# Kernel tuning notes

Hardware: AMD Instinct MI355X
Metric: run time of the kernel (lower is better)

The kernel has to match this reference:

```python
"""Two-layer hybrid bidirectional encoder trunk (parallel head groups: differential attention + multi-head latent attention, then SwiGLU FFN), applied with the same weights to two request batches.

Inputs:  x_prompt (BATCH, SEQ, D_MODEL), x_sample (DEC_BATCH, DEC_SEQ, D_MODEL), plus per-layer weights stacked over DEPTH.
Outputs: (y_prompt (BATCH, SEQ, D_MODEL), y_sample (DEC_BATCH, DEC_SEQ, D_MODEL)).
"""
import math
import jax, jax.numpy as jnp
from jax import lax

D_MODEL = 1024
BATCH = 16
SEQ = 2048
DEPTH = 2
DEC_BATCH = 32
DEC_SEQ = 2048

DIFF_HEADS = 4
DIFF_DH = 64
DIFF_DV = 2 * DIFF_DH
DIFF_WIDTH = DIFF_HEADS * DIFF_DV
MLA_HEADS = 4
MLA_NOPE = 128
MLA_ROPE = 64
MLA_V = 128
Q_LORA = 256
KV_LORA = 128
MLA_WIDTH = MLA_HEADS * MLA_V
MIX_WIDTH = DIFF_WIDTH + MLA_WIDTH
IN_COLS = 3 * DIFF_WIDTH + Q_LORA + KV_LORA + MLA_ROPE
D_FF = ((8 * D_MODEL + 3 * 256 - 1) // (3 * 256)) * 256
ROPE_THETA = 10000.0
Q_BLOCK = 128
EPS = 1e-6


def _rms(x, g):
    xf = x.astype(jnp.float32)
    y = xf * lax.rsqrt(jnp.mean(xf * xf, axis=-1, keepdims=True) + EPS)
    return (y * g.astype(jnp.float32)).astype(x.dtype)


def _rope(x, pos):
    d = x.shape[-1]
    half = d // 2
    inv = 1.0 / (ROPE_THETA ** (jnp.arange(half, dtype=jnp.float32) * 2.0 / d))
    ang = pos.astype(jnp.float32)[:, None] * inv[None, :]
    cos = jnp.cos(ang)[None, :, None, :]
    sin = jnp.sin(ang)[None, :, None, :]
    xf = x.astype(jnp.float32)
    x1, x2 = xf[..., :half], xf[..., half:]
    out = jnp.concatenate([x1 * cos - x2 * sin, x2 * cos + x1 * sin], axis=-1)
    return out.astype(x.dtype)


def _to_blocks(t):
    b, s = t.shape[:2]
    return t.reshape((b, s // Q_BLOCK, Q_BLOCK) + t.shape[2:]).swapaxes(0, 1)


def _from_blocks(t):
    nb, b, qb = t.shape[:3]
    return t.swapaxes(0, 1).reshape((b, nb * qb) + t.shape[3:])


def _diff_attention(q, k, v, lam, subln_g, lam_init):
    b, s = q.shape[:2]
    q = q.reshape(b, s, DIFF_HEADS, 2, DIFF_DH)
    k = k.reshape(b, s, DIFF_HEADS, 2, DIFF_DH)
    scale = DIFF_DH ** -0.5

    def blk(qb):
        sc = jnp.einsum('bqhcd,bkhcd->bhcqk', qb, k).astype(jnp.float32) * scale
        p = jax.nn.softmax(sc, axis=-1)
        a = p[:, :, 0] - lam * p[:, :, 1]
        return jnp.einsum('bhqk,bkhe->bqhe', a.astype(v.dtype), v)

    o = _from_blocks(lax.map(blk, _to_blocks(q)))
    o = _rms(o, subln_g) * (1.0 - lam_init)
    return o.reshape(b, s, DIFF_WIDTH)


def _mla_attention(q_nope, q_pe, k_nope, k_pe, v):
    b, s = q_nope.shape[:2]
    scale = (MLA_NOPE + MLA_ROPE) ** -0.5

    def blk(qs):
        qn, qp = qs
        sc = (jnp.einsum('bqhd,bkhd->bhqk', qn, k_nope)
              + jnp.einsum('bqhr,bkr->bhqk', qp, k_pe)).astype(jnp.float32) * scale
        p = jax.nn.softmax(sc, axis=-1)
        return jnp.einsum('bhqk,bkhd->bqhd', p.astype(v.dtype), v)

    o = _from_blocks(lax.map(blk, (_to_blocks(q_nope), _to_blocks(q_pe))))
    return o.reshape(b, s, MLA_WIDTH)


def _layer(x, pos, l, attn_norm, w_in, lam_q1, lam_k1, lam_q2, lam_k2, diff_subln,
           q_a_norm, w_q_b, kv_a_norm, w_kv_b, w_o, ffn_norm, w_gate, w_up, w_down):
    b, s, _ = x.shape
    h = _rms(x, attn_norm[l])
    z = h @ w_in[l]
    o1 = DIFF_WIDTH
    o2 = o1 + DIFF_WIDTH
    o3 = o2 + DIFF_WIDTH
    o4 = o3 + Q_LORA
    o5 = o4 + KV_LORA
    dq = _rope(z[..., :o1].reshape(b, s, 2 * DIFF_HEADS, DIFF_DH), pos)
    dk = _rope(z[..., o1:o2].reshape(b, s, 2 * DIFF_HEADS, DIFF_DH), pos)
    dv = z[..., o2:o3].reshape(b, s, DIFF_HEADS, DIFF_DV)
    c_q = z[..., o3:o4]
    c_kv = z[..., o4:o5]
    k_pe = z[..., o5:]

    lam_init = 0.8 - 0.6 * math.exp(-0.3 * l)
    lam = (jnp.exp(jnp.sum(lam_q1[l].astype(jnp.float32) * lam_k1[l].astype(jnp.float32)))
           - jnp.exp(jnp.sum(lam_q2[l].astype(jnp.float32) * lam_k2[l].astype(jnp.float32)))
           + lam_init)
    y_diff = _diff_attention(dq, dk, dv, lam, diff_subln[l], lam_init)

    qh = (_rms(c_q, q_a_norm[l]) @ w_q_b[l]).reshape(b, s, MLA_HEADS, MLA_NOPE + MLA_ROPE)
    q_nope = qh[..., :MLA_NOPE]
    q_pe = _rope(qh[..., MLA_NOPE:], pos)
    kvh = (_rms(c_kv, kv_a_norm[l]) @ w_kv_b[l]).reshape(b, s, MLA_HEADS, MLA_NOPE + MLA_V)
    k_nope = kvh[..., :MLA_NOPE]
    v = kvh[..., MLA_NOPE:]
    k_pe = _rope(k_pe[:, :, None, :], pos)[:, :, 0, :]
    y_mla = _mla_attention(q_nope, q_pe, k_nope, k_pe, v)

    x = x + jnp.concatenate([y_diff, y_mla], axis=-1) @ w_o[l]

    h = _rms(x, ffn_norm[l])
    x = x + (jax.nn.silu(h @ w_gate[l]) * (h @ w_up[l])) @ w_down[l]
    return x


def _trunk(x, attn_norm, w_in, lam_q1, lam_k1, lam_q2, lam_k2, diff_subln,
           q_a_norm, w_q_b, kv_a_norm, w_kv_b, w_o, ffn_norm, w_gate, w_up, w_down, final_norm):
    pos = jnp.arange(x.shape[1], dtype=jnp.int32)
    for l in range(DEPTH):
        x = _layer(x, pos, l, attn_norm, w_in, lam_q1, lam_k1, lam_q2, lam_k2, diff_subln,
                   q_a_norm, w_q_b, kv_a_norm, w_kv_b, w_o, ffn_norm, w_gate, w_up, w_down)
    return _rms(x, final_norm)


def setup_inputs(seed: int = 0) -> dict:
    key = jax.random.key(seed)
    ks = jax.random.split(key, 20)
    f32 = jnp.float32

    def w(k, shape, fan_in):
        return jax.random.normal(k, shape, f32) * (fan_in ** -0.5)

    def gain(k, shape):
        return 1.0 + 0.05 * jax.random.normal(k, shape, f32)

    return {
        "x_prompt": jax.random.normal(ks[0], (BATCH, SEQ, D_MODEL), f32),
        "x_sample": jax.random.normal(ks[1], (DEC_BATCH, DEC_SEQ, D_MODEL), f32),
        "attn_norm": gain(ks[2], (DEPTH, D_MODEL)),
        "w_in": w(ks[3], (DEPTH, D_MODEL, IN_COLS), D_MODEL),
        "lam_q1": 0.1 * jax.random.normal(ks[4], (DEPTH, DIFF_DH), f32),
        "lam_k1": 0.1 * jax.random.normal(ks[5], (DEPTH, DIFF_DH), f32),
        "lam_q2": 0.1 * jax.random.normal(ks[6], (DEPTH, DIFF_DH), f32),
        "lam_k2": 0.1 * jax.random.normal(ks[7], (DEPTH, DIFF_DH), f32),
        "diff_subln": gain(ks[8], (DEPTH, DIFF_DV)),
        "q_a_norm": gain(ks[9], (DEPTH, Q_LORA)),
        "w_q_b": w(ks[10], (DEPTH, Q_LORA, MLA_HEADS * (MLA_NOPE + MLA_ROPE)), Q_LORA),
        "kv_a_norm": gain(ks[11], (DEPTH, KV_LORA)),
        "w_kv_b": w(ks[12], (DEPTH, KV_LORA, MLA_HEADS * (MLA_NOPE + MLA_V)), KV_LORA),
        "w_o": w(ks[13], (DEPTH, MIX_WIDTH, D_MODEL), MIX_WIDTH),
        "ffn_norm": gain(ks[14], (DEPTH, D_MODEL)),
        "w_gate": w(ks[15], (DEPTH, D_MODEL, D_FF), D_MODEL),
        "w_up": w(ks[16], (DEPTH, D_MODEL, D_FF), D_MODEL),
        "w_down": w(ks[17], (DEPTH, D_FF, D_MODEL), D_FF),
        "final_norm": gain(ks[18], (D_MODEL,)),
    }


def reference(x_prompt, x_sample, attn_norm, w_in, lam_q1, lam_k1, lam_q2, lam_k2, diff_subln,
              q_a_norm, w_q_b, kv_a_norm, w_kv_b, w_o, ffn_norm, w_gate, w_up, w_down, final_norm):
    y_prompt = _trunk(x_prompt, attn_norm, w_in, lam_q1, lam_k1, lam_q2, lam_k2, diff_subln,
                      q_a_norm, w_q_b, kv_a_norm, w_kv_b, w_o, ffn_norm, w_gate, w_up, w_down, final_norm)
    y_sample = _trunk(x_sample, attn_norm, w_in, lam_q1, lam_k1, lam_q2, lam_k2, diff_subln,
                      q_a_norm, w_q_b, kv_a_norm, w_kv_b, w_o, ffn_norm, w_gate, w_up, w_down, final_norm)
    return (y_prompt, y_sample)
```

## Files before the change

### kernel.hip

```cpp
#include <hip/hip_runtime.h>
#include <hip/hip_cooperative_groups.h>
#include <cstdio>
#include <cstdint>
namespace cg = cooperative_groups;
#ifndef PG8_SP2
#define PG8_SP2 true
#endif
#ifndef PG8_ALIGN
#define PG8_ALIGN true
#endif
__device__ __forceinline__ int ltid() { int t = threadIdx.x; asm volatile("" : "+v"(t)); return t; }
namespace pg8 {
#define PG8_LAS __attribute__((address_space(3)))
typedef unsigned short bf16_t;
typedef short bf16x8 __attribute__((ext_vector_type(8)));
typedef float f32x4 __attribute__((ext_vector_type(4)));
typedef unsigned u32x4 __attribute__((ext_vector_type(4)));
constexpr int BM = 256, BK = 64, HALF = 128, HTB = HALF * BK * 2  , STAGE_BYTES = 8 * HTB, NXCD = 8, WGM = 8;

__host__ __device__ __forceinline__ int lds_byte(int r, int c) { const int st = (r >> 4) * 2 + (c >> 5), rr = r & 15, cc = c & 31, ob = rr * 64 + cc * 2; return st * 1024 + (ob ^ (((ob >> 9) & 1) << 5)); }
__host__ __device__ __forceinline__ void stage_rc(int b, int& R, int& C) { const int st = b / 1024, sb = b % 1024, swz = sb ^ (((sb >> 9) & 1) << 5); R = (st >> 1) * 16 + swz / 64; C = (st & 1) * 32 + (swz % 64) / 2; }
__host__ __device__ __forceinline__ int perm32(int rho) { const int n = rho >> 4, i = rho & 15; return 8 * (i >> 2) + 4 * n + (i & 3); }

struct Unit { int pm, pn; };
// ... 369 lines not shown
#define TK(j_) ((((j_) + rot) & (SEQ / KVBLK - 1)) * KVBLK)
constexpr int v_rd_off(int d0, int ks, int half) { return d0 * 512 + ks * 4096 + half * 2048; }
template <int OFF> __device__ __forceinline__ s16x4 tr_read(int vb) {
    s16x4 r; asm volatile("ds_read_b64_tr_b16 %0, %1 offset:%2" : "=&v"(r) : "v"(vb), "i"(OFF) : "memory"); return r;
}
struct VFrag { s16x4 l0, h0, l1, h1, l2, h2, l3, h3; };
template <int D0> __device__ __forceinline__ void v_reads(VFrag& f, int vb) {
    f.l0 = tr_read<v_rd_off(D0, 0, 0)>(vb); f.h0 = tr_read<v_rd_off(D0, 0, 1)>(vb); f.l1 = tr_read<v_rd_off(D0, 1, 0)>(vb); f.h1 = tr_read<v_rd_off(D0, 1, 1)>(vb);
    f.l2 = tr_read<v_rd_off(D0, 2, 0)>(vb); f.h2 = tr_read<v_rd_off(D0, 2, 1)>(vb); f.l3 = tr_read<v_rd_off(D0, 3, 0)>(vb); f.h3 = tr_read<v_rd_off(D0, 3, 1)>(vb);
}
__device__ __forceinline__ void pv_mma(f32x16& od, const VFrag& f, bf16x8 pa0, bf16x8 pa1, bf16x8 pa2, bf16x8 pa3) {
#define PK(L, H) (bf16x8){L[0], L[1], L[2], L[3], H[0], H[1], H[2], H[3]}
    od = __builtin_amdgcn_mfma_f32_32x32x16_bf16(pa0, PK(f.l0, f.h0), od, 0, 0, 0);
    od = __builtin_amdgcn_mfma_f32_32x32x16_bf16(pa1, PK(f.l1, f.h1), od, 0, 0, 0);
    od = __builtin_amdgcn_mfma_f32_32x32x16_bf16(pa2, PK(f.l2, f.h2), od, 0, 0, 0);
    od = __builtin_amdgcn_mfma_f32_32x32x16_bf16(pa3, PK(f.l3, f.h3), od, 0, 0, 0);
#undef PK
}
__device__ __forceinline__ void pv_d0(f32x16* o, int vb, bf16x8 pa0, bf16x8 pa1, bf16x8 pa2, bf16x8 pa3) {
    VFrag fa, fb;
    v_reads<0>(fa, vb); v_reads<1>(fb, vb);
    asm volatile("s_waitcnt lgkmcnt(8)" ::: "memory"); SBAR(); pv_mma(o[0], fa, pa0, pa1, pa2, pa3);
    v_reads<2>(fa, vb);
    asm volatile("s_waitcnt lgkmcnt(8)" ::: "memory"); SBAR(); pv_mma(o[1], fb, pa0, pa1, pa2, pa3);
    v_reads<3>(fb, vb);
    asm volatile("s_waitcnt lgkmcnt(8)" ::: "memory"); SBAR(); pv_mma(o[2], fa, pa0, pa1, pa2, pa3);
    asm volatile("s_waitcnt lgkmcnt(0)" ::: "memory"); SBAR(); pv_mma(o[3], fb, pa0, pa1, pa2, pa3);
}

template <int D0> __device__ __forceinline__ void pv_one_s(f32x16& od, int vb, bf16x8 pa0, bf16x8 pa1, bf16x8 pa2, bf16x8 pa3) {
    VFrag f; v_reads<D0>(f, vb);
    asm volatile("s_waitcnt lgkmcnt(0)" ::: "memory"); SBAR();
    pv_mma(od, f, pa0, pa1, pa2, pa3);
}
template <bool DB> __device__ __forceinline__ void pv_sel(f32x16* o, int vb, bf16x8 pa0, bf16x8 pa1, bf16x8 pa2, bf16x8 pa3) {
    if constexpr (DB) pv_d0(o, vb, pa0, pa1, pa2, pa3);
    else { pv_one_s<0>(o[0], vb, pa0, pa1, pa2, pa3); pv_one_s<1>(o[1], vb, pa0, pa1, pa2, pa3); pv_one_s<2>(o[2], vb, pa0, pa1, pa2, pa3); pv_one_s<3>(o[3], vb, pa0, pa1, pa2, pa3); }
}

template <int DQK, int ldq, int ldk, int ldv, int VAR>
__device__ __forceinline__ void attn_core(const bf16_t* __restrict__ Qb, const bf16_t* __restrict__ Kh,
                                          const bf16_t* __restrict__ Vh, char* lds, f32x16 (&o)[4], float (&rli)[16], int rot) {
    constexpr int ND = DQK / 16, KROWB = DQK * 2, SHM_K = 64 * KROWB, NKC = DQK / 64, CPR = DQK / 8;
    const int tid = ltid(), wid = tid >> 6, lane = tid & 63, r32 = lane & 31, hi = lane >> 5;
    char* V_lds = lds + LDS_V; char* K_lds = lds + LDS_K;
    float* ws = (float*)(lds + LDS_WS) + wid * 64; float* li_l = ws; float* al_l = ws + 32;
    float m_reg = 0.f, l_reg = 0;
#pragma unroll
    for (int d = 0; d < 4; ++d) o[d] = f32x16{};
    bf16x8 qr[ND];
    const bf16_t* Qw = Qb + (size_t)(wid * 32 + r32) * ldq + hi * 8;
#pragma unroll
    for (int d0 = 0; d0 < ND; ++d0) qr[d0] = *reinterpret_cast<const bf16x8*>(Qw + d0 * 16);
    const int sr = tid >> 4, sc = (tid & 15) * 8, vst0 = v_st(sr, sc), vst1 = v_st(32 + sr, sc);
    int kg_off[NKC], kl_off[NKC];
#pragma unroll
    for (int i = 0; i < NKC; ++i) { const int cid = tid + 512 * i, kr = cid / CPR, kc = cid % CPR; kg_off[i] = kr * ldk + kc * 8; kl_off[i] = kr * KROWB + ((kc * 16) ^ (((kr >> 1) & 7) << 4)); }
    const int vb0 = (int)(uintptr_t)V_lds + v_rd_base(lane);
    bf16x8 vs0, vs1, ks[NKC];
#define SLOAD(k0) do { if constexpr (VAR == 4) break; vs0 = *reinterpret_cast<const bf16x8*>(&Vh[(size_t)((k0) + sr) * ldv + sc]); vs1 = *reinterpret_cast<const bf16x8*>(&Vh[(size_t)((k0) + 32 + sr) * ldv + sc]); \
    _Pragma("unroll") for (int i_ = 0; i_ < NKC; ++i_) ks[i_] = *reinterpret_cast<const bf16x8*>(&Kh[(size_t)(k0) * ldk + kg_off[i_]]); } while (0)
#define SWRITE(b) do { if constexpr (VAR == 4) break; *(bf16x8*)(V_lds + (b) * SHM_V + vst0) = vs0; *(bf16x8*)(V_lds + (b) * SHM_V + vst1) = vs1; \
    _Pragma("unroll") for (int i_ = 0; i_ < NKC; ++i_) *(bf16x8*)(K_lds + (b) * SHM_K + kl_off[i_]) = ks[i_]; } while (0)
#define SWAIT() asm volatile("s_waitcnt vmcnt(0)" ::: "memory")
#define RESC(a) do { if (__any((a) < 1.f)) { if (hi == 0) al_l[r32] = (a); asm volatile("s_waitcnt lgkmcnt(0)" ::: "memory"); \
    _Pragma("unroll") for (int d = 0; d < 4; ++d) _Pragma("unroll") for (int r = 0; r < 16; ++r) o[d][r] *= al_l[crow(r, hi)]; } } while (0)
    f32x16 pA0, pA1, pB0, pB1; float mnA, mnB, alA, alB; bf16x8 pa0, pa1, pa2, pa3; constexpr int NT = SEQ / KVBLK;
    __syncthreads();
    SLOAD(TK(0)); SWAIT(); SWRITE(0); __syncthreads();
    do { if constexpr (VAR != 3) qkt<DQK>(pA0, pA1, K_lds, qr, r32, hi, -m_reg); else { pA0 = f32x16{}; pA1 = f32x16{}; } } while (0); do { if constexpr (VAR != 1) partialSM(pA0, pA1, m_reg, mnA, alA, true); else { mnA = m_reg; alA = 1.f; } } while (0);
    SLOAD(TK(1));
    SWAIT(); SWRITE(1); __syncthreads();
#pragma unroll 1
    for (int j = 1; j + 1 < NT; j += 2) {
        SBAR(); do { if constexpr (VAR != 3) qkt<DQK>(pB0, pB1, K_lds + SHM_K, qr, r32, hi, -m_reg); else { pB0 = f32x16{}; pB1 = f32x16{}; } } while (0);
        do { if constexpr (VAR != 1) finishSM(pA0, pA1, alA, l_reg, pa0, pa1, pa2, pa3); else finishLite(pA0, pA1, pa0, pa1, pa2, pa3); } while (0); SBAR();
        SLOAD(TK(j + 1)); SBAR();
        do { if constexpr (VAR != 2) pv_d0(o, vb0, pa0, pa1, pa2, pa3); } while (0); do { if constexpr (VAR != 1) partialSM(pB0, pB1, m_reg, mnB, alB, false); else { mnB = m_reg; alB = 1.f; } } while (0);
        __syncthreads(); SWAIT(); SWRITE(0);
        RESC(alB); __syncthreads();
        SBAR(); do { if constexpr (VAR != 3) qkt<DQK>(pA0, pA1, K_lds, qr, r32, hi, -m_reg); else { pA0 = f32x16{}; pA1 = f32x16{}; } } while (0);
        do { if constexpr (VAR != 1) finishSM(pB0, pB1, alB, l_reg, pa0, pa1, pa2, pa3); else finishLite(pB0, pB1, pa0, pa1, pa2, pa3); } while (0); SBAR();
        SLOAD(TK(j + 2)); SBAR();
        do { if constexpr (VAR != 2) pv_d0(o, vb0 + SHM_V, pa0, pa1, pa2, pa3); } while (0); do { if constexpr (VAR != 1) partialSM(pA0, pA1, m_reg, mnA, alA, false); else { mnA = m_reg; alA = 1.f; } } while (0);
        __syncthreads(); SWAIT(); SWRITE(1);
        RESC(alA); __syncthreads();
    }
    SBAR(); do { if constexpr (VAR != 3) qkt<DQK>(pB0, pB1, K_lds + SHM_K, qr, r32, hi, -m_reg); else { pB0 = f32x16{}; pB1 = f32x16{}; } } while (0);
    do { if constexpr (VAR != 1) finishSM(pA0, pA1, alA, l_reg, pa0, pa1, pa2, pa3); else finishLite(pA0, pA1, pa0, pa1, pa2, pa3); } while (0); SBAR();
    do { if constexpr (VAR != 2) pv_d0(o, vb0, pa0, pa1, pa2, pa3); } while (0); do { if constexpr (VAR != 1) partialSM(pB0, pB1, m_reg, mnB, alB, false); else { mnB = m_reg; alB = 1.f; } } while (0);
    __syncthreads(); RESC(alB);
    do { if constexpr (VAR != 1) finishSM(pB0, pB1, alB, l_reg, pa0, pa1, pa2, pa3); else finishLite(pB0, pB1, pa0, pa1, pa2, pa3); } while (0); SBAR();
    do { if constexpr (VAR != 2) pv_d0(o, vb0 + SHM_V, pa0, pa1, pa2, pa3); } while (0);
    if (hi == 0) li_l[r32] = l_reg; asm volatile("s_waitcnt lgkmcnt(0)" ::: "memory");
#pragma unroll
    for (int r = 0; r < 16; ++r) rli[r] = __builtin_amdgcn_rcpf(li_l[crow(r, hi)]);
#undef SLOAD
#undef SWRITE
#undef SWAIT
#undef RESC
}

template <int DQK, int ldq, int ldk, int ldv, int VAR, bool MQA>
__device__ __forceinline__ void attn_core1(const bf16_t* __restrict__ Qb, const bf16_t* __restrict__ Kh,
                                           const bf16_t* __restrict__ Vh, char* lds, f32x16 (&o)[4], float (&rli)[16], int rot) {
    constexpr int ND = DQK / 16, KROWB = DQK * 2, SHM_K = 64 * KROWB, NKC = DQK / 64, CPR = DQK / 8;
    const int tid = ltid(), wid = tid >> 6, lane = tid & 63, r32 = lane & 31, hi = lane >> 5;
    char* V_lds = lds + LDS_V; char* K_lds = lds + LDS_K;
    float* ws = (float*)(lds + LDS_WS) + wid * 64; float* li_l = ws; float* al_l = ws + 32;
    float m_reg = 0.f, l_reg = 0;
#pragma unroll
    for (int d = 0; d < 4; ++d) o[d] = f32x16{};
    bf16x8 qr[ND];
    const bf16_t* Qw = MQA ? Qb + (size_t)((wid & 1) * 32 + r32) * ldq + (wid >> 1) * DQK + hi * 8 : Qb + (size_t)(wid * 32 + r32) * ldq + hi * 8;
#pragma unroll
    for (int d0 = 0; d0 < ND; ++d0) qr[d0] = *reinterpret_cast<const bf16x8*>(Qw + d0 * 16);
    const int sr = tid >> 4, sc = (tid & 15) * 8, vst0 = v_st(sr, sc), vst1 = v_st(32 + sr, sc);
    int kg_off[NKC], kl_off[NKC];
#pragma unroll
    for (int i = 0; i < NKC; ++i) { const int cid = tid + 512 * i, kr = cid / CPR, kc = cid % CPR; kg_off[i] = kr * ldk + kc * 8; kl_off[i] = kr * KROWB + ((kc * 16) ^ (((kr >> 1) & 7) << 4)); }
    const int vb0 = (int)(uintptr_t)V_lds + v_rd_base(lane);
    bf16x8 vs0, vs1, ks[NKC];
#define SLOAD(k0) do { if constexpr (VAR == 4) break; vs0 = *reinterpret_cast<const bf16x8*>(&Vh[(size_t)((k0) + sr) * ldv + sc]); vs1 = *reinterpret_cast<const bf16x8*>(&Vh[(size_t)((k0) + 32 + sr) * ldv + sc]); \
    _Pragma("unroll") for (int i_ = 0; i_ < NKC; ++i_) ks[i_] = *reinterpret_cast<const bf16x8*>(&Kh[(size_t)(k0) * ldk + kg_off[i_]]); } while (0)
#define SWRITE(b) do { if constexpr (VAR == 4) break; *(bf16x8*)(V_lds + (b) * SHM_V + vst0) = vs0; *(bf16x8*)(V_lds + (b) * SHM_V + vst1) = vs1; \
    _Pragma("unroll") for (int i_ = 0; i_ < NKC; ++i_) *(bf16x8*)(K_lds + (b) * SHM_K + kl_off[i_]) = ks[i_]; } while (0)
#define SWAIT() asm volatile("s_waitcnt vmcnt(0)" ::: "memory")
#define RESC(a) do { if (__any((a) < 1.f)) { if (hi == 0) al_l[r32] = (a); asm volatile("s_waitcnt lgkmcnt(0)" ::: "memory"); \
    _Pragma("unroll") for (int d = 0; d < 4; ++d) _Pragma("unroll") for (int r = 0; r < 16; ++r) o[d][r] *= al_l[crow(r, hi)]; } } while (0)
    f32x16 p0, p1; float mn, al; bf16x8 pa0, pa1, pa2, pa3; constexpr int NT = SEQ / KVBLK;
    __syncthreads();
    SLOAD(TK(0)); SWAIT(); SWRITE(0); SLOAD(TK(1)); __syncthreads();
#pragma unroll 1
    for (int j = 0; j < NT; ++j) {
        const int cur = j & 1;
        SBAR(); do { if constexpr (VAR != 3) qkt<DQK>(p0, p1, K_lds + cur * SHM_K, qr, r32, hi, -m_reg); else { p0 = f32x16{}; p1 = f32x16{}; } } while (0);
        if (j + 1 < NT) { SWAIT(); SWRITE(cur ^ 1); }
        if (j + 2 < NT) SLOAD(TK(j + 2));
        SBAR();
        do { if constexpr (VAR != 1) partialSM(p0, p1, m_reg, mn, al, j == 0); else { mn = m_reg; al = 1.f; } } while (0); RESC(al);
        do { if constexpr (VAR != 1) finishSM(p0, p1, al, l_reg, pa0, pa1, pa2, pa3); else finishLite(p0, p1, pa0, pa1, pa2, pa3); } while (0); SBAR();
        do { if constexpr (VAR != 2) pv_d0(o, vb0 + cur * SHM_V, pa0, pa1, pa2, pa3); } while (0);
        __syncthreads();
    }
    if (hi == 0) li_l[r32] = l_reg; asm volatile("s_waitcnt lgkmcnt(0)" ::: "memory");
#pragma unroll
    for (int r = 0; r < 16; ++r) rli[r] = __builtin_amdgcn_rcpf(li_l[crow(r, hi)]);
#undef SLOAD
#undef SWRITE
#undef SWAIT
#undef RESC
}

__device__ __forceinline__ bf16_t f2bf(float x) { return (bf16_t)(cvtpk(x, x) & 0xffffu); }
}

struct AttnPtrs { const bf16_t *Qd, *Kd, *Vd, *Qm, *Km, *Vm; bf16_t* AO; float* stash; const float* subln; float lam_init; };

template <int VAR> __device__ __forceinline__ void mla_unit(const AttnPtrs& P, int seq, int qb64, char* lds) {
    const int tid = ltid(), wid = tid >> 6, lane = tid & 63, r32 = lane & 31, hi = lane >> 5;
    const size_t rowq = (size_t)seq * SEQ + qb64 * 64, rowk = (size_t)seq * SEQ;
    att::f32x16 o[4]; float rli[16];
    att::attn_core1<192, 768, 192, 192, VAR, true>(P.Qm + rowq * 768, P.Km + rowk * 192, P.Km + rowk * 192, lds, o, rli, (qb64 & 7) * 4);
    bf16_t* Ow = P.AO + (rowq + (wid & 1) * 32 + 4 * hi) * 1024 + 512 + (wid >> 1) * 128 + r32;
#pragma unroll
    for (int r = 0; r < 16; ++r) { bf16_t* pr = Ow + ((r & 3) + 8 * (r >> 2)) * 1024; asm volatile("" : "+v"(pr));
#pragma unroll
        for (int d0 = 0; d0 < 4; ++d0) pr[d0 * 32] = att::f2bf(o[d0][r] * rli[r]); }
}

template <int VAR> __device__ __forceinline__ void diff_unit(const AttnPtrs& P, int seq, int h, int qb, float lam, char* lds) {
    const int tid = ltid(), wid = tid >> 6, lane = tid & 63, r32 = lane & 31, hi = lane >> 5;
    const size_t rowq = (size_t)seq * SEQ + qb * 256, rowk = (size_t)seq * SEQ;
    float* st = P.stash + (size_t)blockIdx.x * 32768 + tid * 64;
    att::f32x16 o[4]; float rli[16];
    att::attn_core1<64, 512, 512, 512, VAR, false>(P.Qd + rowq * 512 + (2 * h) * 64, P.Kd + rowk * 512 + (2 * h) * 64, P.Vd + rowk * 512 + h * 128, lds, o, rli, qb * 4);
#pragma unroll
    for (int d0 = 0; d0 < 4; ++d0)
#pragma unroll
        for (int r = 0; r < 16; r += 4) *(f32x4*)(st + d0 * 16 + r) = (f32x4){o[d0][r] * rli[r], o[d0][r + 1] * rli[r + 1], o[d0][r + 2] * rli[r + 2], o[d0][r + 3] * rli[r + 3]};
    att::attn_core1<64, 512, 512, 512, VAR, false>(P.Qd + rowq * 512 + (2 * h + 1) * 64, P.Kd + rowk * 512 + (2 * h + 1) * 64, P.Vd + rowk * 512 + h * 128, lds, o, rli, qb * 4);
    float g[4];
#pragma unroll
    for (int d0 = 0; d0 < 4; ++d0) g[d0] = P.subln[d0 * 32 + r32] * (1.0f - P.lam_init);
    bf16_t* Ow = P.AO + (rowq + wid * 32 + 4 * hi) * 1024 + h * 128 + r32;
#pragma unroll
    for (int r = 0; r < 16; ++r) {
        float y[4], s = 0.f;
#pragma unroll
        for (int d0 = 0; d0 < 4; ++d0) { y[d0] = st[d0 * 16 + r] - lam * (o[d0][r] * rli[r]); s += y[d0] * y[d0]; }
        s += __shfl_xor(s, 1); s += __shfl_xor(s, 2); s += __shfl_xor(s, 4); s += __shfl_xor(s, 8); s += __shfl_xor(s, 16);
        const float rn = __builtin_amdgcn_rsqf(s * (1.0f / 128.0f) + EPS);
        bf16_t* pr = Ow + ((r & 3) + 8 * (r >> 2)) * 1024; asm volatile("" : "+v"(pr));
#pragma unroll
        for (int d0 = 0; d0 < 4; ++d0) pr[d0 * 32] = att::f2bf(y[d0] * rn * g[d0]);
    }
}

enum { W_IN = 0, W_Q, W_KV, W_O, W_GU, W_D };
__device__ __forceinline__ int map_in(int p) {
    const int pn = p >> 8, bj = (p >> 7) & 1, wc = (p >> 5) & 3, i = p & 31;
    if (pn < 4) return pn * 256 + wc * 64 + bj * 32 + i;
    if (pn < 7) return p;
    if (bj == 0) return wc < 3 ? 1792 + wc * 32 + i : 1920 + i;
    return wc == 0 ? 1888 + i : (wc == 3 ? 1952 + i : -1);
}
__device__ __forceinline__ int map_q(int p) {
    const int pn = p >> 8, bj = (p >> 7) & 1, wc = (p >> 5) & 3, i = p & 31;
    if (pn < 2) return (2 * pn + bj) * 192 + wc * 32 + i;
    return wc * 192 + 128 + bj * 32 + i;
}
__device__ __forceinline__ void prep_item(const float* W, const float* W2, const float* gain, int K, int ldw, int which, bf16_t* dst, int item, int nkb, float* tile) {
    const int tid = ltid(), pb = item / nkb, kb = item % nkb, p0 = pb * 64, k0 = kb * 64;
    const int pp = tid & 63, p = p0 + pp; int lc = p; const float* src = W;
    if (which == W_IN) lc = map_in(p);
    else if (which == W_Q) lc = map_q(p);
    else if (which == W_GU) { lc = (p >> 8) * 128 + (p & 127); if ((p >> 7) & 1) src = W2; }
#pragma unroll
    for (int i = 0; i < 8; ++i) { const int kk = (tid >> 6) + 8 * i; float v = 0.f;
        if (lc >= 0) { v = src[(size_t)(k0 + kk) * ldw + lc]; if (gain) v *= gain[k0 + kk]; }
        tile[kk * 65 + pp] = v; }
    __syncthreads();
    const int pr = tid >> 3, kc = (tid & 7) * 8; const float* s = tile + kc * 65 + pr;
    u32x4 o; o.x = cvt_pk_bf16(s[0], s[65]); o.y = cvt_pk_bf16(s[130], s[195]); o.z = cvt_pk_bf16(s[260], s[325]); o.w = cvt_pk_bf16(s[390], s[455]);
    *(u32x4*)(dst + (size_t)(p0 + pr) * K + k0 + kc) = o;
    __syncthreads();
}

__device__ __forceinline__ void prep_qkv_item(const float* Wq, const float* gq, const float* Wkv, const float* gkv, bf16_t* dst, int item, float* tile) {
    const int tid = ltid(), pb = item / 6, kb = item % 6, p0 = pb * 64, k0 = kb * 64;
    const int pp = tid & 63, p = p0 + pp;
    const bool isq = p0 < 768; const bool live = isq ? (kb < 4) : (kb >= 4);
    const float* src = isq ? Wq : Wkv; const float* gain = isq ? gq : gkv; const int ldw = isq ? 768 : 1024, kof = isq ? 0 : 256, lc = isq ? map_q(p) : p - 768;
#pragma unroll
    for (int i = 0; i < 8; ++i) { const int kk = (tid >> 6) + 8 * i; float v = 0.f;
        if (live) v = src[(size_t)(k0 + kk - kof) * ldw + lc] * gain[k0 + kk - kof];
        tile[kk * 65 + pp] = v; }
    __syncthreads();
    const int pr = tid >> 3, kc = (tid & 7) * 8; const float* t = tile + kc * 65 + pr;
    u32x4 o; o.x = cvt_pk_bf16(t[0], t[65]); o.y = cvt_pk_bf16(t[130], t[195]); o.z = cvt_pk_bf16(t[260], t[325]); o.w = cvt_pk_bf16(t[390], t[455]);
    *(u32x4*)(dst + (size_t)(p0 + pr) * 384 + k0 + kc) = o;
    __syncthreads();
}

__device__ __forceinline__ void absorb_qk(const float* Wqb_all, const float* gq_all, const float* Wkvb_all, const float* gkv_all, unsigned char* ws, int t) {
    const int kb = t & 31, j = (t >> 5) & 127, h = (t >> 12) & 3, l = t >> 14;
    const float* Wqb = Wqb_all + (size_t)l * 256 * 768 + (size_t)(8 * kb) * 768 + 192 * h;
    const float* Wk = Wkvb_all + (size_t)l * 128 * 1024 + (size_t)j * 1024 + 256 * h;
    float acc[8];
#pragma unroll
    for (int kk = 0; kk < 8; ++kk) acc[kk] = 0.f;
#pragma unroll 1
    for (int i = 0; i < 128; i += 4) {
        const f32x4 b = ld4g(Wk + i);
#pragma unroll
        for (int kk = 0; kk < 8; ++kk) { const f32x4 a = ld4g(Wqb + (size_t)kk * 768 + i); acc[kk] += (a[0] * b[0] + a[1] * b[1]) + (a[2] * b[2] + a[3] * b[3]); }
    }
    const float gk = gkv_all[l * 128 + j]; const float* gq = gq_all + l * 256 + 8 * kb;
    bf16_t* dst = (bf16_t*)(ws + WS_W + l * W_LAYER + OW_Q) + (size_t)((h >> 1) * 256 + (h & 1) * 128 + j) * 256 + 8 * kb;
    u32x4 o; o.x = cvt_pk_bf16(acc[0] * gk * gq[0], acc[1] * gk * gq[1]); o.y = cvt_pk_bf16(acc[2] * gk * gq[2], acc[3] * gk * gq[3]);
    o.z = cvt_pk_bf16(acc[4] * gk * gq[4], acc[5] * gk * gq[5]); o.w = cvt_pk_bf16(acc[6] * gk * gq[6], acc[7] * gk * gq[7]);
    *(GAS u32x4*)dst = o;
}
__device__ __forceinline__ void absorb_vo(const float* Wkvb_all, const float* gkv_all, const float* Wo_all, unsigned char* ws, int t) {
    const int n = t & 1023, jb = (t >> 10) & 15, h = (t >> 14) & 3, l = t >> 16;
    const float* Wv = Wkvb_all + (size_t)l * 128 * 1024 + (size_t)(8 * jb) * 1024 + 256 * h + 128;
    const float* Wo = Wo_all + (size_t)l * DM * DM + (size_t)(512 + 128 * h) * DM + n;
    float acc[8];
#pragma unroll
    for (int jj = 0; jj < 8; ++jj) acc[jj] = 0.f;
#pragma unroll 1
    for (int i = 0; i < 128; i += 4) {
        const float b0 = ld1g(Wo + (size_t)i * DM), b1 = ld1g(Wo + (size_t)(i + 1) * DM), b2 = ld1g(Wo + (size_t)(i + 2) * DM), b3 = ld1g(Wo + (size_t)(i + 3) * DM);
#pragma unroll
        for (int jj = 0; jj < 8; ++jj) { const f32x4 a = ld4g(Wv + (size_t)jj * 1024 + i); acc[jj] += (a[0] * b0 + a[1] * b1) + (a[2] * b2 + a[3] * b3); }
    }
    const float* gk = gkv_all + l * 128 + 8 * jb;
    bf16_t* dst = (bf16_t*)(ws + WS_W + l * W_LAYER + OW_O) + (size_t)n * DM + 512 + 128 * h + 8 * jb;
    u32x4 o; o.x = cvt_pk_bf16(acc[0] * gk[0], acc[1] * gk[1]); o.y = cvt_pk_bf16(acc[2] * gk[2], acc[3] * gk[3]);
    o.z = cvt_pk_bf16(acc[4] * gk[4], acc[5] * gk[5]); o.w = cvt_pk_bf16(acc[6] * gk[6], acc[7] * gk[7]);
    *(GAS u32x4*)dst = o;
}
__device__ __forceinline__ float wave_sum(float v) {
#pragma unroll
    for (int o = 1; o < 64; o <<= 1) v += __shfl_xor(v, o);
    return v;
}


#define LAS __attribute__((address_space(3)))
#define XB_TMO      128
#define XB_XCNT(j)  (256  + 64 * (j))
#define XB_XSUB(j)  (1280 + 64 * (j))
#define XB_XGEN(j)  (2304 + 64 * (j))
#define XB_TOP      3328
#define XB_TOPGEN   3392
#define XCD_BAR_WORDS 3456
#define XB_SPIN_CAP (1u << 18)

__device__ __forceinline__ unsigned xb_ld(unsigned* p)              { return __hip_atomic_load(p, __ATOMIC_RELAXED, __HIP_MEMORY_SCOPE_AGENT); }
__device__ __forceinline__ unsigned xb_add(unsigned* p, unsigned v) { return __hip_atomic_fetch_add(p, v, __ATOMIC_RELAXED, __HIP_MEMORY_SCOPE_AGENT); }
__device__ __forceinline__ unsigned xb_xcc_id() { return (unsigned)__builtin_amdgcn_s_getreg((3 << 11) | 20) & 0xFu; }
#define XB_SPIN(cond, bar) do { unsigned _sp = 0; while (cond) { __builtin_amdgcn_s_sleep(1); \
    if ((++_sp & 255u) == 0u) { if (xb_ld(&(bar)[XB_TMO])) break; if (_sp > XB_SPIN_CAP) { atomicAdd(&(bar)[XB_TMO], 1u); break; } } } } while (0)

struct XcdBarrier {
    unsigned* bar; unsigned x;
    volatile LAS unsigned* st;
};

__device__ __forceinline__ XcdBarrier xcd_barrier_post(unsigned* bar, volatile LAS unsigned* st) {
    XcdBarrier b; b.bar = bar; b.x = xb_xcc_id(); b.st = st;
    if (ltid() == 0) (void)xb_add(&bar[XB_XCNT(b.x)], 1u);
    return b;
}
__device__ __forceinline__ void xcd_barrier_complete(unsigned* bar, unsigned x, unsigned& nloc, unsigned& nx) {
    const unsigned G = gridDim.x * gridDim.y * gridDim.z;
    unsigned sum, cnt, mine, sp = 0u;
    for (;;) {
        sum = 0u; cnt = 0u; mine = 0u;
#pragma unroll
        for (unsigned j = 0; j < 16; ++j) { const unsigned c = xb_ld(&bar[XB_XCNT(j)]); sum += c; cnt += (c > 0u) ? 1u : 0u; mine = (j == x) ? c : mine; }
        if (sum == G) break;
        __builtin_amdgcn_s_sleep(1);
        if ((++sp & 255u) == 0u) { if (xb_ld(&bar[XB_TMO])) break; if (sp > XB_SPIN_CAP) { atomicAdd(&bar[XB_TMO], 1u); break; } }
    }
    nloc = mine > 0u ? mine : 1u; nx = cnt > 0u ? cnt : 1u;
}

__device__ __forceinline__ void xcd_barrier(const XcdBarrier& b) {
    asm volatile("s_waitcnt vmcnt(0)" ::: "memory");
    __syncthreads();
    if (ltid() == 0) {
        unsigned* bar = b.bar;
// ... 226 lines not shown
```

Baseline: 8.342 ms.

## Stream K/V tiles straight into LDS with global_load_lds double buffering

Adds an attention core variant that loads K and V tiles directly from global memory into LDS using the global_load_lds instruction, double-buffered across iterations. It replaces the previous path, which staged tiles through registers and then wrote them to LDS. Both the MLA and differential attention units now call the new core. The goal is to cut register pressure and VGPR-to-LDS write instructions and to overlap the next tile's load with compute. In exchange, each iteration now waits on vmcnt(0), which may expose load latency, and the precomputed swizzled addressing must match the layout the reads expect.

```diff
diff --git a/kernel.hip b/kernel.hip
--- a/kernel.hip
+++ b/kernel.hip
@@ -545,6 +545,54 @@
 #undef RESC
 }
 
+
+template <int DQK, int ldq, int ldk, int ldv, int VAR, bool MQA>
+__device__ __forceinline__ void attn_core1d(const bf16_t* __restrict__ Qb, const bf16_t* __restrict__ Kh,
+                                            const bf16_t* __restrict__ Vh, char* lds, f32x16 (&o)[4], float (&rli)[16], int rot) {
+    constexpr int ND = DQK / 16, KROWB = DQK * 2, SHM_K = 64 * KROWB, NKP = SHM_K / 8192;
+    const int tid = ltid(), wid = tid >> 6, lane = tid & 63, r32 = lane & 31, hi = lane >> 5;
+    const int widu = __builtin_amdgcn_readfirstlane(wid);
+    char* V_lds = lds + LDS_V; char* K_lds = lds + LDS_K;
+    float* ws = (float*)(lds + LDS_WS) + wid * 64; float* li_l = ws; float* al_l = ws + 32;
+    float m_reg = 0.f, l_reg = 0;
+#pragma unroll
+    for (int d = 0; d < 4; ++d) o[d] = f32x16{};
+    bf16x8 qr[ND];
+    const bf16_t* Qw = MQA ? Qb + (size_t)((wid & 1) * 32 + r32) * ldq + (wid >> 1) * DQK + hi * 8 : Qb + (size_t)(wid * 32 + r32) * ldq + hi * 8;
+#pragma unroll
+    for (int d0 = 0; d0 < ND; ++d0) qr[d0] = *reinterpret_cast<const bf16x8*>(Qw + d0 * 16);
+    int kgo[NKP], vgo[2];
+#pragma unroll
+    for (int i = 0; i < NKP; ++i) { const int b = (widu + 8 * i) * 1024 + 16 * lane, kr = b / KROWB, cs = (b % KROWB) >> 4, c = (cs & ~7) | ((cs & 7) ^ ((kr >> 1) & 7)); kgo[i] = kr * ldk + c * 8; }
+#pragma unroll
+    for (int i = 0; i < 2; ++i) { const int b = (widu + 8 * i) * 1024 + 16 * lane, st = b >> 9, w2 = (b & 511) >> 1, kk = (st >> 2) * 8 + (w2 >> 5), k = (kk & ~0xC) | ((kk & 4) << 1) | ((kk & 8) >> 1), c = (st & 3) * 32 + (w2 & 31); vgo[i] = k * ldv + c; }
+    const int vb0 = (int)(uintptr_t)V_lds + v_rd_base(lane);
+    PG8_LAS unsigned char* lds3 = (PG8_LAS unsigned char*)lds;
+#define DMA(k0, buf) do { if constexpr (VAR == 4) break; \
+    _Pragma("unroll") for (int i_ = 0; i_ < NKP; ++i_) __builtin_amdgcn_global_load_lds((const unsigned*)(Kh + (size_t)(k0) * ldk + kgo[i_]), (PG8_LAS unsigned*)(lds3 + LDS_K + (buf) * SHM_K + (widu + 8 * i_) * 1024), 16, 0, 0); \
+    _Pragma("unroll") for (int i_ = 0; i_ < 2; ++i_) __builtin_amdgcn_global_load_lds((const unsigned*)(Vh + (size_t)(k0) * ldv + vgo[i_]), (PG8_LAS unsigned*)(lds3 + LDS_V + (buf) * SHM_V + (widu + 8 * i_) * 1024), 16, 0, 0); } while (0)
+#define RESC(a) do { if (__any((a) < 1.f)) { if (hi == 0) al_l[r32] = (a); asm volatile("s_waitcnt lgkmcnt(0)" ::: "memory"); \
+    _Pragma("unroll") for (int d = 0; d < 4; ++d) _Pragma("unroll") for (int r = 0; r < 16; ++r) o[d][r] *= al_l[crow(r, hi)]; } } while (0)
+    f32x16 p0, p1; float mn, al; bf16x8 pa0, pa1, pa2, pa3; constexpr int NT = SEQ / KVBLK;
+    __syncthreads();
+    DMA(TK(0), 0); asm volatile("s_waitcnt vmcnt(0)" ::: "memory"); __syncthreads();
+#pragma unroll 1
+    for (int j = 0; j < NT; ++j) {
+        const int cur = j & 1;
+        if (j + 1 < NT) DMA(TK(j + 1), cur ^ 1);
+        SBAR(); do { if constexpr (VAR != 3) qkt<DQK>(p0, p1, K_lds + cur * SHM_K, qr, r32, hi, -m_reg); else { p0 = f32x16{}; p1 = f32x16{}; } } while (0);
+        do { if constexpr (VAR != 1) partialSM(p0, p1, m_reg, mn, al, j == 0); else { mn = m_reg; al = 1.f; } } while (0); RESC(al);
+        do { if constexpr (VAR != 1) finishSM(p0, p1, al, l_reg, pa0, pa1, pa2, pa3); else finishLite(p0, p1, pa0, pa1, pa2, pa3); } while (0); SBAR();
+        do { if constexpr (VAR != 2) pv_d0(o, vb0 + cur * SHM_V, pa0, pa1, pa2, pa3); } while (0);
+        asm volatile("s_waitcnt vmcnt(0)" ::: "memory");
+        __syncthreads();
+    }
+    if (hi == 0) li_l[r32] = l_reg; asm volatile("s_waitcnt lgkmcnt(0)" ::: "memory");
+#pragma unroll
+    for (int r = 0; r < 16; ++r) rli[r] = __builtin_amdgcn_rcpf(li_l[crow(r, hi)]);
+#undef DMA
+#undef RESC
+}
 __device__ __forceinline__ bf16_t f2bf(float x) { return (bf16_t)(cvtpk(x, x) & 0xffffu); }
 }
 
@@ -554,7 +602,7 @@
     const int tid = ltid(), wid = tid >> 6, lane = tid & 63, r32 = lane & 31, hi = lane >> 5;
     const size_t rowq = (size_t)seq * SEQ + qb64 * 64, rowk = (size_t)seq * SEQ;
     att::f32x16 o[4]; float rli[16];
-    att::attn_core1<192, 768, 192, 192, VAR, true>(P.Qm + rowq * 768, P.Km + rowk * 192, P.Km + rowk * 192, lds, o, rli, (qb64 & 7) * 4);
+    att::attn_core1d<192, 768, 192, 192, VAR, true>(P.Qm + rowq * 768, P.Km + rowk * 192, P.Km + rowk * 192, lds, o, rli, (qb64 & 7) * 4);
     bf16_t* Ow = P.AO + (rowq + (wid & 1) * 32 + 4 * hi) * 1024 + 512 + (wid >> 1) * 128 + r32;
 #pragma unroll
     for (int r = 0; r < 16; ++r) { bf16_t* pr = Ow + ((r & 3) + 8 * (r >> 2)) * 1024; asm volatile("" : "+v"(pr));
@@ -567,12 +615,12 @@
     const size_t rowq = (size_t)seq * SEQ + qb * 256, rowk = (size_t)seq * SEQ;
     float* st = P.stash + (size_t)blockIdx.x * 32768 + tid * 64;
     att::f32x16 o[4]; float rli[16];
-    att::attn_core1<64, 512, 512, 512, VAR, false>(P.Qd + rowq * 512 + (2 * h) * 64, P.Kd + rowk * 512 + (2 * h) * 64, P.Vd + rowk * 512 + h * 128, lds, o, rli, qb * 4);
+    att::attn_core1d<64, 512, 512, 512, VAR, false>(P.Qd + rowq * 512 + (2 * h) * 64, P.Kd + rowk * 512 + (2 * h) * 64, P.Vd + rowk * 512 + h * 128, lds, o, rli, qb * 4);
 #pragma unroll
     for (int d0 = 0; d0 < 4; ++d0)
 #pragma unroll
         for (int r = 0; r < 16; r += 4) *(f32x4*)(st + d0 * 16 + r) = (f32x4){o[d0][r] * rli[r], o[d0][r + 1] * rli[r + 1], o[d0][r + 2] * rli[r + 2], o[d0][r + 3] * rli[r + 3]};
-    att::attn_core1<64, 512, 512, 512, VAR, false>(P.Qd + rowq * 512 + (2 * h + 1) * 64, P.Kd + rowk * 512 + (2 * h + 1) * 64, P.Vd + rowk * 512 + h * 128, lds, o, rli, qb * 4);
+    att::attn_core1d<64, 512, 512, 512, VAR, false>(P.Qd + rowq * 512 + (2 * h + 1) * 64, P.Kd + rowk * 512 + (2 * h + 1) * 64, P.Vd + rowk * 512 + h * 128, lds, o, rli, qb * 4);
     float g[4];
 #pragma unroll
     for (int d0 = 0; d0 < 4; ++d0) g[d0] = P.subln[d0 * 32 + r32] * (1.0f - P.lam_init);
```

Result: faster. 8.159 ms (-2.2%).
